# Kernel tuning notes

Measured on AMD Instinct MI355X. Metric: run time of the kernel, lower is better.

The kernel has to match this reference:

```python
"""Hybrid parallel-branch backbone for a flow-matching generator over latent tokens.

Each of DEPTH layers is one sandwich-normalised, adaLN-modulated mixer sub-layer. Three token
mixers run in parallel on the same modulated RMS-normalised input, all fed by ONE combined
input projection whose columns are partitioned among:
  (A) FNet-style 2-D Fourier mixing over (positions, group channels), 4 channel groups,
  (B) bidirectional grouped-query attention with per-head q/k RMSNorm and 2-D axial rotary
      positions, swept in 128-query blocks,
  (C) LFM2-style short gated convolution  B * conv3(C * W_in x),
 plus a SiLU gate path per branch (Mamba-block style widening) and per-channel sigmoid merge
 gates (one per branch). Branches are projected to D_MODEL, merged by the sigmoid gates, and
 passed through one output projection; post-RMSNorm times the adaLN gate is added to the residual.
Context tokens form an un-noised prefix that passes through the same weights, modulated by c_ctx;
context tokens read only context tokens, latent tokens attend to latent + all context keys in one
softmax; Fourier and convolution mixers treat the two streams as separate sequences.

Inputs: x (BATCH, SEQ, D_MODEL), c (BATCH, D_MODEL), ctx (BATCH, CTX_LEN, D_MODEL), c_ctx (D_MODEL,),
per-layer parameters stacked on a leading DEPTH axis.
Output: latent stream (BATCH, SEQ, D_MODEL).
"""
import jax, jax.numpy as jnp
from jax import lax
import numpy as np

D_MODEL = 2048
BATCH = 1
SEQ = 8192
DEPTH = 4

CTX_LEN = 256
GRID_W = 64

HEAD_DIM = 128
N_HEADS = D_MODEL // HEAD_DIM
N_KV_HEADS = N_HEADS // 4
ATTN_DIM = N_HEADS * HEAD_DIM
KV_DIM = N_KV_HEADS * HEAD_DIM
Q_BLOCK = 128
ROPE_THETA = 10000.0

F_GROUPS = 4
F_DIM = D_MODEL // 2
F_GROUP_DIM = F_DIM // F_GROUPS

CONV_DIM = D_MODEL // 2
CONV_WIDTH = 3

N_BRANCH = 3
EPS = 1e-6

IN_SIZES = (
    ATTN_DIM,
    KV_DIM,
    KV_DIM,
    ATTN_DIM,
    F_DIM,
    F_DIM,
    CONV_DIM,
    CONV_DIM,
    CONV_DIM,
    CONV_DIM,
    N_BRANCH * D_MODEL,
)
IN_COLS = int(sum(IN_SIZES))
IN_OFFSETS = tuple(int(v) for v in np.cumsum(IN_SIZES)[:-1])
KV_START = ATTN_DIM
KV_END = ATTN_DIM + 2 * KV_DIM


def rmsnorm(x, g):
    xf = x.astype(jnp.float32)
    y = xf * lax.rsqrt(jnp.mean(xf * xf, axis=-1, keepdims=True) + EPS)
    return (y * g.astype(jnp.float32)).astype(x.dtype)


def rope_axis(x, pos):
    n = x.shape[-1]
    half = n // 2
    freqs = ROPE_THETA ** (-jnp.arange(half, dtype=jnp.float32) / half)
    ang = pos.astype(jnp.float32)[:, None] * freqs[None, :]
    cos = jnp.cos(ang)[None, :, None, :]
    sin = jnp.sin(ang)[None, :, None, :]
    xf = x.astype(jnp.float32)
    x1, x2 = xf[..., :half], xf[..., half:]
    out = jnp.concatenate([x1 * cos - x2 * sin, x1 * sin + x2 * cos], axis=-1)
    return out.astype(x.dtype)


def rope_2d(x, row, col):
    h = HEAD_DIM // 2
    return jnp.concatenate([rope_axis(x[..., :h], row), rope_axis(x[..., h:], col)], axis=-1)


def attend(q, k, v):
    b, sq, _, dh = q.shape
    g = N_HEADS // N_KV_HEADS
    nb = sq // Q_BLOCK
    scale = 1.0 / float(np.sqrt(dh))
    qb = q.reshape(b, nb, Q_BLOCK, N_KV_HEADS, g, dh).transpose(1, 0, 3, 4, 2, 5)
    kt = k.transpose(0, 2, 1, 3)
    vt = v.transpose(0, 2, 1, 3)

    def block(qi):
        s = jnp.einsum('bkgqd,bkld->bkgql', qi, kt).astype(jnp.float32) * scale
        p = jax.nn.softmax(s, axis=-1).astype(vt.dtype)
        return jnp.einsum('bkgql,bkld->bkgqd', p, vt)

    o = lax.map(block, qb)
    return o.transpose(1, 0, 4, 2, 3, 5).reshape(b, sq, N_HEADS * dh)


def fourier_mix(u):
    b, s, _ = u.shape
    ug = u.reshape(b, s, F_GROUPS, F_GROUP_DIM).astype(jnp.float32)
    y = jnp.fft.fft2(ug, axes=(1, 3), norm="ortho").real
    return y.reshape(b, s, F_DIM).astype(u.dtype)


def short_conv(u, w, bias):
    up = jnp.pad(u, ((0, 0), (1, 1), (0, 0)))
    return up[:, :-2] * w[0] + up[:, 1:-1] * w[1] + up[:, 2:] * w[2] + bias


def heads_qk(q, k, qn, kn):
    b, s, _ = q.shape
    q = rmsnorm(q.reshape(b, s, N_HEADS, HEAD_DIM), qn)
    k = rmsnorm(k.reshape(b, s, N_KV_HEADS, HEAD_DIM), kn)
    return q, k


def merge_branches(attn, ag, fx, fg, cx, cb, cc, cg, ml,
                   w_attn_o, w_f_mix, w_f_o, conv_w, conv_b, w_conv_o, w_out):
    silu = jax.nn.silu
    y_a = (attn * silu(ag)) @ w_attn_o
    y_f = ((fourier_mix(fx) @ w_f_mix) * silu(fg)) @ w_f_o
    y_c = (cb * short_conv(cc * cx, conv_w, conv_b) * silu(cg)) @ w_conv_o
    g = jax.nn.sigmoid(ml.astype(jnp.float32)).astype(ml.dtype)
    g = g.reshape(ml.shape[:-1] + (N_BRANCH, D_MODEL))
    m = g[..., 0, :] * y_a + g[..., 1, :] * y_f + g[..., 2, :] * y_c
    return m @ w_out


def setup_inputs(seed: int = 0) -> dict:
    key = jax.random.key(seed)
    ks = jax.random.split(key, 20)
    f32 = jnp.float32
    D = D_MODEL

    def nrm(k, shape, scale):
        return jax.random.normal(k, shape, f32) * scale

    return {
        "x": nrm(ks[0], (BATCH, SEQ, D), 1.0),
        "c": nrm(ks[1], (BATCH, D), 1.0),
        "ctx": nrm(ks[2], (BATCH, CTX_LEN, D), 1.0),
        "c_ctx": nrm(ks[3], (D,), 1.0),
        "w_mod": nrm(ks[4], (DEPTH, D, 3 * D), 0.5 * D ** -0.5),
        "b_mod": nrm(ks[5], (DEPTH, 3 * D), 0.01),
        "g_pre": 1.0 + nrm(ks[6], (DEPTH, D), 0.01),
        "g_post": 1.0 + nrm(ks[7], (DEPTH, D), 0.01),
        "w_in": nrm(ks[8], (DEPTH, D, IN_COLS), D ** -0.5),
        "q_norm": 1.0 + nrm(ks[9], (DEPTH, HEAD_DIM), 0.01),
        "k_norm": 1.0 + nrm(ks[10], (DEPTH, HEAD_DIM), 0.01),
        "w_attn_o": nrm(ks[11], (DEPTH, ATTN_DIM, D), ATTN_DIM ** -0.5),
        "w_f_mix": nrm(ks[12], (DEPTH, F_DIM, F_DIM), F_DIM ** -0.5),
        "w_f_o": nrm(ks[13], (DEPTH, F_DIM, D), F_DIM ** -0.5),
        "conv_w": nrm(ks[14], (DEPTH, CONV_WIDTH, CONV_DIM), CONV_WIDTH ** -0.5),
        "conv_b": nrm(ks[15], (DEPTH, CONV_DIM), 0.01),
        "w_conv_o": nrm(ks[16], (DEPTH, CONV_DIM, D), CONV_DIM ** -0.5),
        "w_out": nrm(ks[17], (DEPTH, D, D), D ** -0.5),
    }


def reference(x, c, ctx, c_ctx, w_mod, b_mod, g_pre, g_post, w_in, q_norm, k_norm,
              w_attn_o, w_f_mix, w_f_o, conv_w, conv_b, w_conv_o, w_out):
    S = x.shape[1]
    ROWS = S // GRID_W
    row = jnp.repeat(jnp.arange(ROWS, dtype=jnp.int32), GRID_W, total_repeat_length=S)
    col = jnp.tile(jnp.arange(GRID_W, dtype=jnp.int32), ROWS)

    sc_lat = jax.nn.silu(c)
    sc_ctx = jax.nn.silu(c_ctx)[None]
    h_ctx_stream = ctx

    for l in range(DEPTH):
        last = l == DEPTH - 1
        mod = sc_lat @ w_mod[l] + b_mod[l]
        shift, scale, gate = jnp.split(mod, 3, axis=-1)
        mod_c = sc_ctx @ w_mod[l] + b_mod[l]
        shift_c, scale_c, gate_c = jnp.split(mod_c, 3, axis=-1)

        h = rmsnorm(x, g_pre[l]) * (1.0 + scale[:, None, :]) + shift[:, None, :]
        hc = rmsnorm(h_ctx_stream, g_pre[l]) * (1.0 + scale_c[:, None, :]) + shift_c[:, None, :]

        q, k, v, ag, fx, fg, cx, cb, cc, cg, ml = jnp.split(h @ w_in[l], IN_OFFSETS, axis=-1)
        q, k = heads_qk(q, k, q_norm[l], k_norm[l])
        q = rope_2d(q, row, col)
        k = rope_2d(k, row, col)
        v = v.reshape(v.shape[0], S, N_KV_HEADS, HEAD_DIM)

        if last:
            kv_c = hc @ w_in[l][:, KV_START:KV_END]
            k_c, v_c = jnp.split(kv_c, 2, axis=-1)
            k_c = rmsnorm(k_c.reshape(k_c.shape[0], CTX_LEN, N_KV_HEADS, HEAD_DIM), k_norm[l])
        else:
            (q_c, k_c, v_c, ag_c, fx_c, fg_c, cx_c, cb_c, cc_c, cg_c, ml_c) = jnp.split(
                hc @ w_in[l], IN_OFFSETS, axis=-1)
            q_c, k_c = heads_qk(q_c, k_c, q_norm[l], k_norm[l])
        v_c = v_c.reshape(v_c.shape[0], CTX_LEN, N_KV_HEADS, HEAD_DIM)

        k_all = jnp.concatenate([jnp.broadcast_to(k_c, (k.shape[0],) + k_c.shape[1:]), k], axis=1)
        v_all = jnp.concatenate([jnp.broadcast_to(v_c, (v.shape[0],) + v_c.shape[1:]), v], axis=1)
        attn = attend(q, k_all, v_all)
        out = merge_branches(attn, ag, fx, fg, cx, cb, cc, cg, ml,
                             w_attn_o[l], w_f_mix[l], w_f_o[l], conv_w[l], conv_b[l],
                             w_conv_o[l], w_out[l])

        if not last:
            attn_c = attend(q_c, k_c, v_c)
            out_c = merge_branches(attn_c, ag_c, fx_c, fg_c, cx_c, cb_c, cc_c, cg_c, ml_c,
                                   w_attn_o[l], w_f_mix[l], w_f_o[l], conv_w[l], conv_b[l],
                                   w_conv_o[l], w_out[l])
            h_ctx_stream = h_ctx_stream + gate_c[:, None, :] * rmsnorm(out_c, g_post[l])

        x = x + gate[:, None, :] * rmsnorm(out, g_post[l])

    return x
```

## Files before the change

kernel.hip:

```cpp
#include <hip/hip_runtime.h>
#include <hip/hip_cooperative_groups.h>
#include <cstdio>
#include <cstdint>
namespace cg = cooperative_groups;

#define LAS __attribute__((address_space(3)))
typedef unsigned short bf16_t;
typedef short bf16x8 __attribute__((ext_vector_type(8)));
typedef short s16x4 __attribute__((ext_vector_type(4)));
typedef float f32x4 __attribute__((ext_vector_type(4)));
typedef float f32x16 __attribute__((ext_vector_type(16)));
typedef unsigned u32x4 __attribute__((ext_vector_type(4)));
typedef unsigned u32x2 __attribute__((ext_vector_type(2)));

constexpr int DM = 2048, SEQ = 8192, CTX = 256, ROWS = SEQ + CTX, DEPTH = 4, INC = 17408;
constexpr int OQ = 0, OKK = 2048, OV = 2560, OAG = 3072, OFX = 5120, OFG = 6144, OCX = 7168, OCB = 8192, OCC = 9216, OCG = 10240, OML = 11264;
constexpr float EPS = 1e-6f;
constexpr size_t APL = (size_t)(SEQ + CTX) * 2048, WPL = (size_t)2048 * 2048;
constexpr int CLD = 2048;
constexpr int MLD = 2048 + 64;
constexpr int ZCH = 32768 + 256;
constexpr int LDS_STAGE = 131072, LDS_BYTES = LDS_STAGE + 64;
constexpr int NTHREADS = 512;

// ... 111 lines not shown
    for (long it = gt; it < 2 * 512 * 32; it += gn) { const int which = (int)(it >> 14), rr = (int)(it & 16383), r = rr >> 5, s0 = (rr & 31) * 8, k = r & 255; const bool isin = r >= 256;
        bf16_t* A = (bf16_t*)(ws + (which ? WS_TCH : WS_ACTX)); const float sgn = (which && isin) ? -0.0625f : 0.0625f;
        float v[8];
#pragma unroll
        for (int j = 0; j < 8; ++j) { const int ph = (k * (s0 + j)) & 255; const float x = (float)ph * (1.0f / 256.0f); v[j] = (isin ? __builtin_amdgcn_sinf(x) : __builtin_amdgcn_cosf(x)) * sgn; }
        u32x4 w; w.x = cvtpk(v[0], v[1]); w.y = cvtpk(v[2], v[3]); w.z = cvtpk(v[4], v[5]); w.w = cvtpk(v[6], v[7]);
        *(u32x4*)(A + (size_t)r * 256 + s0) = w; }
    for (long it = gt; it < 128 * 32; it += gn) { const int pos = (int)(it >> 5), i = (int)(it & 31);
        const float freq = exp2f(-(float)i * (13.287712379549449f / 32.0f));
        const float ang = (float)pos * freq;
        double rev = (double)ang * 0.15915494309189535; rev -= floor(rev);
        const float xr = (float)rev;
        float2 cs; cs.x = __builtin_amdgcn_cosf(xr); cs.y = __builtin_amdgcn_sinf(xr);
        ((float2*)(ws + WS_ROPE))[it] = cs; }
    { f32x4* xs = (f32x4*)(ws + WS_XS); const f32x4* cx = (const f32x4*)p.in[I_CTX]; const f32x4* xx = (const f32x4*)p.in[I_X];
      const long nc = (long)CTX * DM / 4, nt = (long)ROWS * DM / 4;
      for (long it = gt; it < nt; it += gn) xs[it] = (it < nc) ? cx[it] : xx[it - nc]; }
}

__device__ __forceinline__ void rownorm_phase(const Params& p, int l) {
    int tid_ = threadIdx.x; asm volatile("" : "+v"(tid_));
    const int tid = tid_, lane = tid & 63, wid = tid >> 6;
    unsigned char* ws = p.ws;
    const int gw = blockIdx.x * 8 + wid, nw = gridDim.x * 8;
    const float* mod = (const float*)(ws + WS_MOD);
    for (int row = gw; row < ROWS; row += nw) {
        const int isctx = row < CTX ? 1 : 0;
        if (l == 4 && isctx) continue;
        float* xrow = (float*)(ws + WS_XS) + (size_t)row * DM;
        f32x4 xv[8];
#pragma unroll
        for (int i = 0; i < 8; ++i) xv[i] = *(const f32x4*)(xrow + lane * 4 + i * 256);
        if (l > 0) {
            const bf16_t* orow = (const bf16_t*)(ws + WS_OUTB) + (size_t)row * DM;
            f32x4 ov[8]; float ss = 0.f;
#pragma unroll
            for (int i = 0; i < 8; ++i) {
                if (isctx) { const float* pp = (const float*)(ws + WS_OUTP) + (size_t)row * DM + lane * 4 + i * 256;
                    ov[i] = (*(const f32x4*)pp + *(const f32x4*)(pp + (size_t)CTX * DM)) + (*(const f32x4*)(pp + (size_t)2 * CTX * DM) + *(const f32x4*)(pp + (size_t)3 * CTX * DM)); }
                else { const u32x2 w = *(const u32x2*)(orow + lane * 4 + i * 256); ov[i] = (f32x4){bflo(w.x), bfhi(w.x), bflo(w.y), bfhi(w.y)}; }
                ss += ov[i][0] * ov[i][0] + ov[i][1] * ov[i][1] + ov[i][2] * ov[i][2] + ov[i][3] * ov[i][3]; }
            ss = wave_sum(ss);
            const float rstd = rsqrtf(ss * (1.0f / DM) + EPS);
            const float* gate = mod + (size_t)((l - 1) * 2 + isctx) * 6144 + 4096;
            const float* gpost = p.in[I_GPOST] + (size_t)(l - 1) * DM;
#pragma unroll
            for (int i = 0; i < 8; ++i) { const f32x4 g = *(const f32x4*)(gate + lane * 4 + i * 256), gp = *(const f32x4*)(gpost + lane * 4 + i * 256);
                xv[i] = xv[i] + g * ((ov[i] * rstd) * gp); }
            if (l == 4) { float* orow2 = p.out + (size_t)(row - CTX) * DM;
#pragma unroll
                for (int i = 0; i < 8; ++i) *(f32x4*)(orow2 + lane * 4 + i * 256) = xv[i];
                continue; }
#pragma unroll
            for (int i = 0; i < 8; ++i) *(f32x4*)(xrow + lane * 4 + i * 256) = xv[i];
        }
        float ss = 0.f;
#pragma unroll
        for (int i = 0; i < 8; ++i) ss += xv[i][0] * xv[i][0] + xv[i][1] * xv[i][1] + xv[i][2] * xv[i][2] + xv[i][3] * xv[i][3];
        ss = wave_sum(ss);
        const float rstd = rsqrtf(ss * (1.0f / DM) + EPS);
        const float* ml = mod + (size_t)(l * 2 + isctx) * 6144;
        const float* gpre = p.in[I_GPRE] + (size_t)l * DM;
        bf16_t* hrow = (bf16_t*)(ws + WS_H) + (size_t)row * DM;
#pragma unroll
        for (int i = 0; i < 8; ++i) { const int c = lane * 4 + i * 256;
            const f32x4 sh = *(const f32x4*)(ml + c), scl = *(const f32x4*)(ml + 2048 + c), gp = *(const f32x4*)(gpre + c);
            const f32x4 hv = ((xv[i] * rstd) * gp) * (1.0f + scl) + sh;
            u32x2 w; w.x = cvtpk(hv[0], hv[1]); w.y = cvtpk(hv[2], hv[3]);
            *(u32x2*)(hrow + c) = w; }
    }
}

__device__ __forceinline__ void ew_phase(const Params& p, int l) {
// ... 43 lines not shown
        bf16_t* Acat = (bf16_t*)(ws + WS_ACAT);
        const float* cw = p.in[I_CW] + (size_t)l * 3 * 1024; const float* cbias = p.in[I_CB] + (size_t)l * 1024;
        for (long it = gt; it < (long)(ROWS / 4) * 128; it += gn) { const int row0 = (int)(it >> 7) * 4, c0 = (int)(it & 127) * 8;
            const bf16_t* pr = P + (size_t)row0 * INC;
            const bool hp = (row0 != 0) && (row0 != CTX), hn = (row0 + 4 != CTX) && (row0 + 4 != ROWS);
            const u32x4 z = {0u, 0u, 0u, 0u};
            u32x4 xv[6], kv[6], bb[4], gg[4];
            xv[0] = hp ? *(const u32x4*)(pr - INC + OCX + c0) : z; kv[0] = hp ? *(const u32x4*)(pr - INC + OCC + c0) : z;
#pragma unroll
            for (int r = 0; r < 4; ++r) { xv[r + 1] = *(const u32x4*)(pr + (size_t)r * INC + OCX + c0); kv[r + 1] = *(const u32x4*)(pr + (size_t)r * INC + OCC + c0);
                bb[r] = *(const u32x4*)(pr + (size_t)r * INC + OCB + c0); gg[r] = *(const u32x4*)(pr + (size_t)r * INC + OCG + c0); }
            xv[5] = hn ? *(const u32x4*)(pr + (size_t)4 * INC + OCX + c0) : z; kv[5] = hn ? *(const u32x4*)(pr + (size_t)4 * INC + OCC + c0) : z;
            float w0[8], w1[8], w2[8], bs[8];
#pragma unroll
            for (int j = 0; j < 8; ++j) { w0[j] = cw[c0 + j]; w1[j] = cw[1024 + c0 + j]; w2[j] = cw[2048 + c0 + j]; bs[j] = cbias[c0 + j]; }
            float uu[6][8];
#pragma unroll
            for (int r = 0; r < 6; ++r)
#pragma unroll
                for (int q = 0; q < 4; ++q) { uu[r][2 * q] = bflo(xv[r][q]) * bflo(kv[r][q]); uu[r][2 * q + 1] = bfhi(xv[r][q]) * bfhi(kv[r][q]); }
#pragma unroll
            for (int r = 0; r < 4; ++r) { float res[8];
#pragma unroll
                for (int q = 0; q < 4; ++q) {
                    { const int j = 2 * q; const float cv = uu[r][j] * w0[j] + uu[r + 1][j] * w1[j] + uu[r + 2][j] * w2[j] + bs[j]; res[j] = bflo(bb[r][q]) * cv * siluf_(bflo(gg[r][q])); }
                    { const int j = 2 * q + 1; const float cv = uu[r][j] * w0[j] + uu[r + 1][j] * w1[j] + uu[r + 2][j] * w2[j] + bs[j]; res[j] = bfhi(bb[r][q]) * cv * siluf_(bfhi(gg[r][q])); } }
                u32x4 w; w.x = cvtpk(res[0], res[1]); w.y = cvtpk(res[2], res[3]); w.z = cvtpk(res[4], res[5]); w.w = cvtpk(res[6], res[7]);
                *(u32x4*)(Acat + 2 * APL + (size_t)(row0 + r) * CLD + c0) = w; }
        }
    }
}

constexpr int BM = 256, BK = 64, HALF = 128, HTB = HALF * BK * 2;
__device__ __forceinline__ int lds_byte(int r, int c) { const int st = (r >> 4) * 2 + (c >> 5), rr = r & 15, cc = c & 31, ob = rr * 64 + cc * 2; return st * 1024 + (ob ^ (((ob >> 9) & 1) << 5)); }
__device__ __forceinline__ void stage_rc(int b, int& R, int& C) { const int st = b / 1024, sb = b % 1024, swz = sb ^ (((sb >> 9) & 1) << 5); R = (st >> 1) * 16 + swz / 64; C = (st & 1) * 32 + (swz % 64) / 2; }
__device__ __forceinline__ int perm32(int rho) { const int n = rho >> 4, i = rho & 15; return 8 * (i >> 2) + 4 * n + (i & 3); }

enum { G_FOLD = 0, G_IN, G_XT, G_F1, G_F2, G_DFTC, G_MIX, G_MERGE, G_OUT, G_MERGEC };
enum { M_BF16 = 0, M_MIX, M_MERGE0, M_MERGE1, M_MERGE2, M_F32, M_F1, M_F2, M_MG0, M_MG1, M_MG2 };
struct Unit { const char* a; const char* b; char* o; const char* aux; char* m; int nt, mode, ldo; };

__device__ __forceinline__ void static_order(int w, int nM, int nN, int& pm, int& pn) {
    const int nwg = nM * nN, q = nwg / 8, r = nwg % 8, xcd = w % 8, off = w / 8;
    const int wg = (xcd < r ? xcd * (q + 1) : r * (q + 1) + (xcd - r) * q) + off;
    const int nig = 8 * nN, gid = wg / nig, fm = gid * 8, gsz = (nM - fm) < 8 ? (nM - fm) : 8;
    pm = fm + ((wg % nig) % gsz); pn = (wg % nig) / gsz;
}

__device__ __forceinline__ bool get_unit(int gid, int l, int i, unsigned char* ws, Unit& u) {
    const int G = gridDim.x, c = blockIdx.x;
    u.aux = nullptr; u.m = nullptr;
    switch (gid) {
    case G_FOLD: { const int L = i * G + c; if (L >= 128) return false;
        const int ll = L >> 5, g = (L >> 3) & 3, pm = (L >> 1) & 3, pnn = L & 1;
        u.a = (const char*)(ws + WS_WMIXR + ll * SZ_WMIXR) + ((size_t)pm * 256 * 1024 + g * 256) * 2;
        u.b = (const char*)(ws + WS_TCH) + (size_t)pnn * 256 * 256 * 2;
        u.o = (char*)(ws + WS_WMIX + ll * SZ_WMIX) + ((size_t)pm * 256 * 2048 + pnn * 1024 + g * 256) * 2;
        u.nt = 4; u.mode = M_BF16; u.ldo = 2048; return true; }
    case G_IN: { const int L = i * G + c; if (L >= 2116) return false;
        if (L < 2112) { int pm, pn; static_order(L, 33, 64, pm, pn); const int pnp = pn < 20 ? pn : pn + 4;
            u.a = (const char*)(ws + WS_H) + (size_t)pm * 256 * DM * 2;
            u.b = (const char*)(ws + WS_WINT + l * SZ_WINT) + (size_t)pnp * 256 * DM * 2;
            u.o = (char*)(ws + WS_P) + ((size_t)pm * 256 * INC + pnp * 256) * 2; u.ldo = INC; }
        else { const int pm = L - 2112;
            u.a = (const char*)(ws + WS_WINT + l * SZ_WINT) + (size_t)(OFX + pm * 256) * DM * 2;
            u.b = (const char*)(ws + WS_H);
// ... 20 lines not shown
        u.o = (char*)(ws + WS_PQ) + ((size_t)pm * 1024 + pn * 256) * 2;
        u.nt = 4; u.mode = M_BF16; u.ldo = 2048; return true; }
    case G_MIX: { const int L = i * G + (G - 1 - c); if (L >= 132) return false; const int pm = L >> 2, pn = L & 3;
        u.a = (const char*)(ws + WS_PQ) + (size_t)pm * 256 * 2048 * 2;
        u.b = (const char*)(ws + WS_WMIX + l * SZ_WMIX) + (size_t)pn * 256 * 2048 * 2;
        u.aux = (const char*)(ws + WS_P) + ((size_t)pm * 256 * INC + OFG + pn * 256) * 2;
        u.o = (char*)(ws + WS_ACAT) + (APL + (size_t)pm * 256 * CLD + pn * 256) * 2;
        u.nt = 32; u.mode = M_MIX; u.ldo = CLD; return true; }
    case G_MERGE: {
        if (i < 3) { const int T = c, sub = i; if (T >= 256) return false;
            int pm, pn; static_order(T, 32, 8, pm, pn); pm += 1;
            u.a = (const char*)(ws + WS_ACAT) + ((size_t)sub * APL + (size_t)pm * 256 * CLD) * 2;
            u.b = (const char*)(ws + WS_WCAT + l * SZ_WCAT) + ((size_t)sub * WPL + (size_t)pn * 256 * CLD) * 2;
            u.aux = (const char*)(ws + WS_P) + ((size_t)pm * 256 * INC + OML + sub * 2048 + pn * 256) * 2;
            u.m = (char*)(ws + WS_MBUF) + ((size_t)pm * 256 * MLD + pn * 256) * 4;
            u.o = (char*)(ws + WS_MB) + ((size_t)pm * 256 * 2048 + pn * 256) * 2;
            u.nt = sub == 0 ? 32 : 16; u.mode = M_MG0 + sub; u.ldo = 2048; return true; }
        return false; }
    case G_MERGEC: {
        if (i == 0 && l < DEPTH - 1 && c >= G - 64) { const int pc = c - (G - 64), pn = pc >> 3, q = pc & 7;
            const int sub = q < 4 ? 0 : (q < 6 ? 1 : 2), kcol = q < 4 ? q * 512 : (q < 6 ? (q - 4) * 512 : (q - 6) * 512);
            u.a = (const char*)(ws + WS_ACAT) + ((size_t)sub * APL + kcol) * 2;
            u.b = (const char*)(ws + WS_WCAT + l * SZ_WCAT) + ((size_t)sub * WPL + (size_t)pn * 256 * CLD + kcol) * 2;
            u.aux = (const char*)(ws + WS_P) + ((size_t)OML + sub * 2048 + pn * 256) * 2;
            u.m = (char*)(ws + WS_MP) + ((size_t)q * CTX * MLD + pn * 256) * 4;
            u.o = nullptr; u.nt = 8; u.mode = M_MERGE0; u.ldo = 2048; return true; }
        return false; }
    case G_OUT: {
        const int piece = l >> 4; l &= 15;
        if (i != 0) return false;
        if (!piece) { if (c >= 256) return false; int pm, pn; static_order(c, 32, 8, pm, pn); pm += 1;
            u.a = (const char*)(ws + WS_MB) + (size_t)pm * 256 * 2048 * 2;
            u.b = (const char*)(ws + WS_WOUT + l * SZ_WOUT) + (size_t)pn * 256 * 2048 * 2;
            u.o = (char*)(ws + WS_OUTB) + ((size_t)pm * 256 * 2048 + pn * 256) * 2;
            u.nt = 32; u.mode = M_BF16; u.ldo = 2048; return true; }
        if (l < DEPTH - 1 && c >= G - 32) { const int pc = c - (G - 32), pn = pc >> 2, kp = pc & 3;
            u.a = (const char*)(ws + WS_MB) + (size_t)kp * 512 * 2;
            u.b = (const char*)(ws + WS_WOUT + l * SZ_WOUT) + ((size_t)pn * 256 * 2048 + kp * 512) * 2;
            u.o = (char*)(ws + WS_OUTP) + ((size_t)kp * CTX * 2048 + pn * 256) * 4;
            u.nt = 8; u.mode = M_F32; u.ldo = 2048; return true; }
        return false; }
    }
    return false;
}

__device__ __forceinline__ void epilogue(const f32x4 (&acc)[2][2][4][2], const Unit& u, int wr, int wc, int fr, int fq) {
    unsigned r0 = wr * 64 + fr, c0 = wc * 32 + 8 * fq;
    asm volatile("" : "+v"(r0), "+v"(c0));
    if (u.mode == M_BF16) {
        const unsigned base = (r0 * (unsigned)u.ldo + c0) * 2u;
#pragma unroll
        for (int ai = 0; ai < 2; ++ai)
#pragma unroll
            for (int m = 0; m < 4; ++m) { char* rowp = u.o + (size_t)(ai * HALF + m * 16) * u.ldo * 2;
#pragma unroll
                for (int bj = 0; bj < 2; ++bj) { const f32x4 v0 = acc[ai][bj][m][0], v1 = acc[ai][bj][m][1];
                    u32x4 w; w.x = cvtpk(v0[0], v0[1]); w.y = cvtpk(v0[2], v0[3]); w.z = cvtpk(v1[0], v1[1]); w.w = cvtpk(v1[2], v1[3]);
                    *(u32x4*)(rowp + base + bj * HALF * 2) = w; } }
    } else if (u.mode == M_MIX) {
        const unsigned base = (r0 * (unsigned)u.ldo + c0) * 2u, abase = (r0 * (unsigned)INC + c0) * 2u;
#pragma unroll
        for (int ai = 0; ai < 2; ++ai)
#pragma unroll
            for (int m = 0; m < 4; ++m) { char* rowp = u.o + (size_t)(ai * HALF + m * 16) * u.ldo * 2; const char* ap = u.aux + (size_t)(ai * HALF + m * 16) * INC * 2;
#pragma unroll
                for (int bj = 0; bj < 2; ++bj) { const f32x4 v0 = acc[ai][bj][m][0], v1 = acc[ai][bj][m][1]; const u32x4 g = *(const u32x4*)(ap + abase + bj * HALF * 2);
                    u32x4 w; w.x = cvtpk(v0[0] * siluf_(bflo(g.x)), v0[1] * siluf_(bfhi(g.x))); w.y = cvtpk(v0[2] * siluf_(bflo(g.y)), v0[3] * siluf_(bfhi(g.y)));
                    w.z = cvtpk(v1[0] * siluf_(bflo(g.z)), v1[1] * siluf_(bfhi(g.z))); w.w = cvtpk(v1[2] * siluf_(bflo(g.w)), v1[3] * siluf_(bfhi(g.w)));
                    *(u32x4*)(rowp + base + bj * HALF * 2) = w; }
                if (m & 1) __builtin_amdgcn_sched_barrier(0); }
    } else if (u.mode == M_F32) {
        const unsigned base = (r0 * (unsigned)u.ldo + c0) * 4u;
#pragma unroll
        for (int ai = 0; ai < 2; ++ai)
#pragma unroll
            for (int m = 0; m < 4; ++m) { char* rowp = u.o + (size_t)(ai * HALF + m * 16) * u.ldo * 4;
#pragma unroll
                for (int bj = 0; bj < 2; ++bj) { *(f32x4*)(rowp + base + bj * HALF * 4) = acc[ai][bj][m][0]; *(f32x4*)(rowp + base + bj * HALF * 4 + 16) = acc[ai][bj][m][1]; } }
    } else if (u.mode == M_MG0 || u.mode == M_MG1) {
    } else if (u.mode == M_MG2) {
        const unsigned abase = (r0 * (unsigned)INC + c0) * 2u, obase = (r0 * 2048u + c0) * 2u;
#pragma unroll
        for (int ai = 0; ai < 2; ++ai)
#pragma unroll
            for (int m = 0; m < 4; ++m) { const int rr = ai * HALF + m * 16; const char* ap = u.aux + (size_t)rr * INC * 2; char* rowp = u.o + (size_t)rr * 2048 * 2;
#pragma unroll
                for (int bj = 0; bj < 2; ++bj) { f32x4 v0 = acc[ai][bj][m][0], v1 = acc[ai][bj][m][1]; const u32x4 g = *(const u32x4*)(ap + abase + bj * HALF * 2);
                    v0[0] *= sigmoidf_(bflo(g.x)); v0[1] *= sigmoidf_(bfhi(g.x)); v0[2] *= sigmoidf_(bflo(g.y)); v0[3] *= sigmoidf_(bfhi(g.y));
                    v1[0] *= sigmoidf_(bflo(g.z)); v1[1] *= sigmoidf_(bfhi(g.z)); v1[2] *= sigmoidf_(bflo(g.w)); v1[3] *= sigmoidf_(bfhi(g.w));
                    u32x4 w; w.x = cvtpk(v0[0], v0[1]); w.y = cvtpk(v0[2], v0[3]); w.z = cvtpk(v1[0], v1[1]); w.w = cvtpk(v1[2], v1[3]); *(u32x4*)(rowp + obase + bj * HALF * 2) = w; }
                if (m == 3) __builtin_amdgcn_sched_barrier(0); }
    } else if (u.mode == M_F1) {
        const int s2 = u.ldo;
        const unsigned kb0 = (c0 >> 1);
        float tc[2][4], ts[2][4];
#pragma unroll
        for (int bj = 0; bj < 2; ++bj)
#pragma unroll
            for (int j = 0; j < 4; ++j) { const float x = (float)((bj * 64 + kb0 + j) * s2) * (1.0f / 8192.0f); tc[bj][j] = __builtin_amdgcn_cosf(x); ts[bj][j] = __builtin_amdgcn_sinf(x); }
        const unsigned base = r0 * (unsigned)ZCH + kb0 * 256u;
#pragma unroll
        for (int ai = 0; ai < 2; ++ai)
#pragma unroll
            for (int m = 0; m < 4; ++m) { char* rowp = u.o + (size_t)(ai * HALF + m * 16) * ZCH;
#pragma unroll
                for (int bj = 0; bj < 2; ++bj) { const f32x4 v0 = acc[ai][bj][m][0], v1 = acc[ai][bj][m][1];
                    const float zr[4] = {v0[0], v0[2], v1[0], v1[2]}, zi[4] = {v0[1], v0[3], v1[1], v1[3]};
#pragma unroll
                    for (int j = 0; j < 4; ++j) { const float pr = zr[j] * tc[bj][j] + zi[j] * ts[bj][j], pi = zi[j] * tc[bj][j] - zr[j] * ts[bj][j];
                        *(unsigned*)(rowp + base + (bj * 64 + j) * 256) = cvtpk(pr, pi); } } }
    } else if (u.mode == M_F2) {
        const unsigned fr_ = r0 & 15u, wr_ = r0 >> 6;
        const unsigned base = ((128u * fr_) * 2048u + wr_ * 1024u + c0) * 2u;
#pragma unroll
        for (int ai = 0; ai < 2; ++ai)
#pragma unroll
            for (int m = 0; m < 4; ++m) { char* rowp = u.o + (size_t)(ai + 2048 * m) * 2048 * 2;
#pragma unroll
                for (int bj = 0; bj < 2; ++bj) { const f32x4 v0 = acc[ai][bj][m][0], v1 = acc[ai][bj][m][1];
                    u32x4 w; w.x = cvtpk(v0[0], v0[1]); w.y = cvtpk(v0[2], v0[3]); w.z = cvtpk(v1[0], v1[1]); w.w = cvtpk(v1[2], v1[3]);
                    *(u32x4*)(rowp + base + bj * HALF * 2) = w; } }
    } else {
        const unsigned abase = (r0 * (unsigned)INC + c0) * 2u, mbase = (r0 * (unsigned)MLD + c0) * 4u;
#pragma unroll
        for (int ai = 0; ai < 2; ++ai)
#pragma unroll
            for (int m = 0; m < 4; ++m) { const int rr = ai * HALF + m * 16; const char* ap = u.aux + (size_t)rr * INC * 2; char* mp = u.m + (size_t)rr * MLD * 4;
#pragma unroll
                for (int bj = 0; bj < 2; ++bj) { f32x4 v0 = acc[ai][bj][m][0], v1 = acc[ai][bj][m][1]; const u32x4 g = *(const u32x4*)(ap + abase + bj * HALF * 2);
                    v0[0] *= sigmoidf_(bflo(g.x)); v0[1] *= sigmoidf_(bfhi(g.x)); v0[2] *= sigmoidf_(bflo(g.y)); v0[3] *= sigmoidf_(bfhi(g.y));
                    v1[0] *= sigmoidf_(bflo(g.z)); v1[1] *= sigmoidf_(bfhi(g.z)); v1[2] *= sigmoidf_(bflo(g.w)); v1[3] *= sigmoidf_(bfhi(g.w));
                    *(f32x4*)(mp + mbase + bj * HALF * 4) = v0; *(f32x4*)(mp + mbase + bj * HALF * 4 + 16) = v1; }
                if (m & 1) __builtin_amdgcn_sched_barrier(0); }
    }
}

__device__ __forceinline__ void rescale_or_reset(f32x4 (&acc)[2][2][4][2], const Unit& u, int wr, int wc, int fr, int fq) {
    const unsigned msk = (u.mode == M_MG0 || u.mode == M_MG1) ? 0xffffffffu : 0u;
    unsigned r0 = wr * 64 + fr, c0 = wc * 32 + 8 * fq;
    asm volatile("" : "+v"(r0), "+v"(c0));
    const unsigned abase = (r0 * (unsigned)INC + c0) * 2u;
#pragma unroll
    for (int ai = 0; ai < 2; ++ai)
#pragma unroll
        for (int m = 0; m < 4; ++m) { const char* ap = u.aux + (size_t)(ai * HALF + m * 16) * INC * 2;
#pragma unroll
            for (int bj = 0; bj < 2; ++bj) {
                const u32x4 ga = *(const u32x4*)(ap + abase + bj * HALF * 2), gb = *(const u32x4*)(ap + abase + bj * HALF * 2 + 4096);
                const unsigned wa[4] = {ga.x, ga.y, ga.z, ga.w}, wb[4] = {gb.x, gb.y, gb.z, gb.w};
                float f[8];
#pragma unroll
                for (int e = 0; e < 4; ++e) {
                    const float rl = (1.0f + __expf(-bflo(wb[e]))) * __builtin_amdgcn_rcpf(1.0f + __expf(-bflo(wa[e])));
                    const float rh = (1.0f + __expf(-bfhi(wb[e]))) * __builtin_amdgcn_rcpf(1.0f + __expf(-bfhi(wa[e])));
                    f[2 * e] = __uint_as_float(__float_as_uint(rl) & msk); f[2 * e + 1] = __uint_as_float(__float_as_uint(rh) & msk); }
                acc[ai][bj][m][0] *= (f32x4){f[0], f[1], f[2], f[3]}; acc[ai][bj][m][1] *= (f32x4){f[4], f[5], f[6], f[7]};
            }
            if (m & 1) __builtin_amdgcn_sched_barrier(0);
        }
}

__device__ __forceinline__ void gemm_phase(LAS unsigned char* lds, int gid, int l, unsigned char* ws) {
    int tid_ = threadIdx.x; asm volatile("" : "+v"(tid_));
    const int tid = tid_, wid = __builtin_amdgcn_readfirstlane(tid >> 6), lane = tid & 63, wr = wid >> 2, wc = wid & 3, fr = lane & 15, fq = lane >> 4;
    int lda, ldb;
    int ldbv = 0;
    switch (gid) { case G_FOLD: lda = 1024; ldb = 256; break; case G_IN: lda = 2048; ldb = 2048; break; case G_XT: lda = 2048; ldb = 2048; ldbv = 64 * 2048; break;
                   case G_F1: lda = ROWS; ldb = 128; break; case G_F2: lda = 256; ldb = ZCH / 2; break;
                   case G_DFTC: lda = 256; ldb = ROWS; break; case G_MIX: lda = 2048; ldb = 2048; break; case G_MERGE: case G_MERGEC: lda = CLD; ldb = CLD; break; default: lda = 2048; ldb = 2048; break; }
    if (ldbv == 0) ldbv = ldb;
    Unit cur, nxt; int ui = 0;
    if (!get_unit(gid, l, 0, ws, cur)) return;
    unsigned voffA[2], voffB[2];
#pragma unroll
    for (int i = 0; i < 2; ++i) { int R, C; stage_rc(tid * 16 + i * 8192, R, C); const int Rb = (R & ~31) + perm32(R & 31);
        voffA[i] = (unsigned)(R * lda + C) * 2u; voffB[i] = (unsigned)(Rb * ldbv + C) * 2u; }
    const size_t kstep = (size_t)(BK * 2);
    const size_t hstepA = (size_t)HALF * lda * 2, hstepB = (gid == G_XT) ? (size_t)ldb * 2 : (size_t)HALF * ldb * 2;
    const unsigned ldsw = (unsigned)wid * 1024u;
    const int aoff = lds_byte(wr * 64 + fr, fq * 8), boff = lds_byte(wc * 32 + fr, fq * 8);
#define PG8_SA(b, h) (((b) * 2 + (h)) * HTB)
#define PG8_SB(b, h) ((4 + (b) * 2 + (h)) * HTB)
#define PG8_STAGE(bufoff, gbase, voff) do { _Pragma("unroll") for (int _i = 0; _i < 2; ++_i) \
        __builtin_amdgcn_global_load_lds((const unsigned*)((const char*)(gbase) + (voff)[_i]), (LAS unsigned*)(lds + (bufoff) + ldsw + _i * 8192), 16, 0, 0); } while (0)
#define PG8_LDA(dst, b, h) do { _Pragma("unroll") for (int m = 0; m < 4; ++m) _Pragma("unroll") for (int k = 0; k < 2; ++k) dst[m][k] = *(const LAS bf16x8*)(lds + PG8_SA(b, h) + aoff + m * 2048 + k * 1024); } while (0)
#define PG8_LDB(dst, b, h) do { _Pragma("unroll") for (int n = 0; n < 2; ++n) _Pragma("unroll") for (int k = 0; k < 2; ++k) dst[n][k] = *(const LAS bf16x8*)(lds + PG8_SB(b, h) + boff + n * 2048 + k * 1024); } while (0)
#define PG8_MMA(ai, bj, At, Bt) do { __builtin_amdgcn_s_setprio(1); _Pragma("unroll") for (int m = 0; m < 4; ++m) _Pragma("unroll") for (int n = 0; n < 2; ++n) _Pragma("unroll") for (int k = 0; k < 2; ++k) \
        acc[ai][bj][m][n] = __builtin_amdgcn_mfma_f32_16x16x32_bf16(Bt[n][k], At[m][k], acc[ai][bj][m][n], 0, 0, 0); __builtin_amdgcn_s_setprio(0); } while (0)
#define PG8_WAIT_V(n) asm volatile("s_waitcnt vmcnt(" #n ")" ::: "memory")
#define PG8_WAIT_L(n) asm volatile("s_waitcnt lgkmcnt(" #n ")" ::: "memory")
#define PG8_BAR __builtin_amdgcn_s_barrier()
#define PG8_SCHED __builtin_amdgcn_sched_barrier(0)
    f32x4 acc[2][2][4][2];
#pragma unroll
    for (int a = 0; a < 2; ++a)
#pragma unroll
        for (int b = 0; b < 2; ++b)
#pragma unroll
            for (int m = 0; m < 4; ++m)
#pragma unroll
                for (int n = 0; n < 2; ++n) acc[a][b][m][n] = (f32x4){0.f, 0.f, 0.f, 0.f};
    bf16x8 At[4][2], B0[2][2], B1[2][2];
    const char* cA = cur.a; const char* cB = cur.b;
    PG8_STAGE(PG8_SB(0, 0), cB, voffB); PG8_STAGE(PG8_SA(0, 0), cA, voffA); PG8_STAGE(PG8_SB(0, 1), cB + hstepB, voffB); PG8_STAGE(PG8_SA(0, 1), cA + hstepA, voffA);
    if (wr == 1) PG8_BAR;
    PG8_WAIT_V(4); PG8_BAR;
    PG8_STAGE(PG8_SB(1, 0), cB + kstep, voffB); PG8_STAGE(PG8_SA(1, 0), cA + kstep, voffA); PG8_STAGE(PG8_SB(1, 1), cB + hstepB + kstep, voffB);
    PG8_WAIT_V(6); PG8_BAR;
    for (;;) {
        const bool has_next = get_unit(gid, l, ui + 1, ws, nxt);
        const char* nA = has_next ? nxt.a : cA; const char* nB = has_next ? nxt.b : cB;
// ... 389 lines not shown
```

Measured before the change: 7.194 ms.

## Interleave GEMM B-tile column mapping, write output projection in fp32, prefetch epilogue gates

Changes how each wave's B-operand rows map to output columns: instead of two 128-column halves, each wave now covers a contiguous 64-column span made of two 32-column chunks. The B staging offsets, half-step strides and epilogue column offsets are updated to match, with a special mapping for the XT transform. The output projection now stores fp32 instead of bf16, so the row-norm phase reads fp32 directly, which doubles that buffer's traffic but removes a rounding step. The MIX and MG2 epilogues batch their gate loads ahead of the math to overlap memory latency.

After: 7.108 ms. About the same (-1.2%).

```diff
diff --git a/kernel.hip b/kernel.hip
--- a/kernel.hip
+++ b/kernel.hip
@@ -167,13 +167,13 @@
 #pragma unroll
         for (int i = 0; i < 8; ++i) xv[i] = *(const f32x4*)(xrow + lane * 4 + i * 256);
         if (l > 0) {
-            const bf16_t* orow = (const bf16_t*)(ws + WS_OUTB) + (size_t)row * DM;
+            const float* orow = (const float*)(ws + WS_OUTB) + (size_t)row * DM;
             f32x4 ov[8]; float ss = 0.f;
 #pragma unroll
             for (int i = 0; i < 8; ++i) {
                 if (isctx) { const float* pp = (const float*)(ws + WS_OUTP) + (size_t)row * DM + lane * 4 + i * 256;
                     ov[i] = (*(const f32x4*)pp + *(const f32x4*)(pp + (size_t)CTX * DM)) + (*(const f32x4*)(pp + (size_t)2 * CTX * DM) + *(const f32x4*)(pp + (size_t)3 * CTX * DM)); }
-                else { const u32x2 w = *(const u32x2*)(orow + lane * 4 + i * 256); ov[i] = (f32x4){bflo(w.x), bfhi(w.x), bflo(w.y), bfhi(w.y)}; }
+                else ov[i] = *(const f32x4*)(orow + lane * 4 + i * 256);
                 ss += ov[i][0] * ov[i][0] + ov[i][1] * ov[i][1] + ov[i][2] * ov[i][2] + ov[i][3] * ov[i][3]; }
             ss = wave_sum(ss);
             const float rstd = rsqrtf(ss * (1.0f / DM) + EPS);
@@ -283,6 +283,7 @@
 }
 
 constexpr int BM = 256, BK = 64, HALF = 128, HTB = HALF * BK * 2;
+constexpr int BJC = 32;
 __device__ __forceinline__ int lds_byte(int r, int c) { const int st = (r >> 4) * 2 + (c >> 5), rr = r & 15, cc = c & 31, ob = rr * 64 + cc * 2; return st * 1024 + (ob ^ (((ob >> 9) & 1) << 5)); }
 __device__ __forceinline__ void stage_rc(int b, int& R, int& C) { const int st = b / 1024, sb = b % 1024, swz = sb ^ (((sb >> 9) & 1) << 5); R = (st >> 1) * 16 + swz / 64; C = (st & 1) * 32 + (swz % 64) / 2; }
 __device__ __forceinline__ int perm32(int rho) { const int n = rho >> 4, i = rho & 15; return 8 * (i >> 2) + 4 * n + (i & 3); }
@@ -369,8 +370,8 @@
         if (!piece) { if (c >= 256) return false; int pm, pn; static_order(c, 32, 8, pm, pn); pm += 1;
             u.a = (const char*)(ws + WS_MB) + (size_t)pm * 256 * 2048 * 2;
             u.b = (const char*)(ws + WS_WOUT + l * SZ_WOUT) + (size_t)pn * 256 * 2048 * 2;
-            u.o = (char*)(ws + WS_OUTB) + ((size_t)pm * 256 * 2048 + pn * 256) * 2;
-            u.nt = 32; u.mode = M_BF16; u.ldo = 2048; return true; }
+            u.o = (char*)(ws + WS_OUTB) + ((size_t)pm * 256 * 2048 + pn * 256) * 4;
+            u.nt = 32; u.mode = M_F32; u.ldo = 2048; return true; }
         if (l < DEPTH - 1 && c >= G - 32) { const int pc = c - (G - 32), pn = pc >> 2, kp = pc & 3;
             u.a = (const char*)(ws + WS_MB) + (size_t)kp * 512 * 2;
             u.b = (const char*)(ws + WS_WOUT + l * SZ_WOUT) + ((size_t)pn * 256 * 2048 + kp * 512) * 2;
@@ -382,7 +383,7 @@
 }
 
 __device__ __forceinline__ void epilogue(const f32x4 (&acc)[2][2][4][2], const Unit& u, int wr, int wc, int fr, int fq) {
-    unsigned r0 = wr * 64 + fr, c0 = wc * 32 + 8 * fq;
+    unsigned r0 = wr * 64 + fr, c0 = wc * 64 + 8 * fq;
     asm volatile("" : "+v"(r0), "+v"(c0));
     if (u.mode == M_BF16) {
         const unsigned base = (r0 * (unsigned)u.ldo + c0) * 2u;
@@ -393,19 +394,26 @@
 #pragma unroll
                 for (int bj = 0; bj < 2; ++bj) { const f32x4 v0 = acc[ai][bj][m][0], v1 = acc[ai][bj][m][1];
                     u32x4 w; w.x = cvtpk(v0[0], v0[1]); w.y = cvtpk(v0[2], v0[3]); w.z = cvtpk(v1[0], v1[1]); w.w = cvtpk(v1[2], v1[3]);
-                    *(u32x4*)(rowp + base + bj * HALF * 2) = w; } }
+                    *(u32x4*)(rowp + base + bj * BJC * 2) = w; } }
     } else if (u.mode == M_MIX) {
         const unsigned base = (r0 * (unsigned)u.ldo + c0) * 2u, abase = (r0 * (unsigned)INC + c0) * 2u;
 #pragma unroll
-        for (int ai = 0; ai < 2; ++ai)
-#pragma unroll
-            for (int m = 0; m < 4; ++m) { char* rowp = u.o + (size_t)(ai * HALF + m * 16) * u.ldo * 2; const char* ap = u.aux + (size_t)(ai * HALF + m * 16) * INC * 2;
-#pragma unroll
-                for (int bj = 0; bj < 2; ++bj) { const f32x4 v0 = acc[ai][bj][m][0], v1 = acc[ai][bj][m][1]; const u32x4 g = *(const u32x4*)(ap + abase + bj * HALF * 2);
-                    u32x4 w; w.x = cvtpk(v0[0] * siluf_(bflo(g.x)), v0[1] * siluf_(bfhi(g.x))); w.y = cvtpk(v0[2] * siluf_(bflo(g.y)), v0[3] * siluf_(bfhi(g.y)));
-                    w.z = cvtpk(v1[0] * siluf_(bflo(g.z)), v1[1] * siluf_(bfhi(g.z))); w.w = cvtpk(v1[2] * siluf_(bflo(g.w)), v1[3] * siluf_(bfhi(g.w)));
-                    *(u32x4*)(rowp + base + bj * HALF * 2) = w; }
-                if (m & 1) __builtin_amdgcn_sched_barrier(0); }
+        for (int ai = 0; ai < 2; ++ai) {
+            u32x4 g[4][2];
+#pragma unroll
+            for (int m = 0; m < 4; ++m)
+#pragma unroll
+                for (int bj = 0; bj < 2; ++bj) g[m][bj] = *(const u32x4*)(u.aux + (size_t)(ai * HALF + m * 16) * INC * 2 + abase + bj * BJC * 2);
+            __builtin_amdgcn_sched_barrier(0);
+#pragma unroll
+            for (int m = 0; m < 4; ++m) { char* rowp = u.o + (size_t)(ai * HALF + m * 16) * u.ldo * 2;
+#pragma unroll
+                for (int bj = 0; bj < 2; ++bj) { const f32x4 v0 = acc[ai][bj][m][0], v1 = acc[ai][bj][m][1]; const u32x4 gg = g[m][bj];
+                    u32x4 w; w.x = cvtpk(v0[0] * siluf_(bflo(gg.x)), v0[1] * siluf_(bfhi(gg.x))); w.y = cvtpk(v0[2] * siluf_(bflo(gg.y)), v0[3] * siluf_(bfhi(gg.y)));
+                    w.z = cvtpk(v1[0] * siluf_(bflo(gg.z)), v1[1] * siluf_(bfhi(gg.z))); w.w = cvtpk(v1[2] * siluf_(bflo(gg.w)), v1[3] * siluf_(bfhi(gg.w)));
+                    *(u32x4*)(rowp + base + bj * BJC * 2) = w; } }
+            __builtin_amdgcn_sched_barrier(0);
+        }
     } else if (u.mode == M_F32) {
         const unsigned base = (r0 * (unsigned)u.ldo + c0) * 4u;
 #pragma unroll
@@ -413,20 +421,27 @@
 #pragma unroll
             for (int m = 0; m < 4; ++m) { char* rowp = u.o + (size_t)(ai * HALF + m * 16) * u.ldo * 4;
 #pragma unroll
-                for (int bj = 0; bj < 2; ++bj) { *(f32x4*)(rowp + base + bj * HALF * 4) = acc[ai][bj][m][0]; *(f32x4*)(rowp + base + bj * HALF * 4 + 16) = acc[ai][bj][m][1]; } }
+                for (int bj = 0; bj < 2; ++bj) { *(f32x4*)(rowp + base + bj * BJC * 4) = acc[ai][bj][m][0]; *(f32x4*)(rowp + base + bj * BJC * 4 + 16) = acc[ai][bj][m][1]; } }
     } else if (u.mode == M_MG0 || u.mode == M_MG1) {
     } else if (u.mode == M_MG2) {
         const unsigned abase = (r0 * (unsigned)INC + c0) * 2u, obase = (r0 * 2048u + c0) * 2u;
 #pragma unroll
-        for (int ai = 0; ai < 2; ++ai)
-#pragma unroll
-            for (int m = 0; m < 4; ++m) { const int rr = ai * HALF + m * 16; const char* ap = u.aux + (size_t)rr * INC * 2; char* rowp = u.o + (size_t)rr * 2048 * 2;
-#pragma unroll
-                for (int bj = 0; bj < 2; ++bj) { f32x4 v0 = acc[ai][bj][m][0], v1 = acc[ai][bj][m][1]; const u32x4 g = *(const u32x4*)(ap + abase + bj * HALF * 2);
-                    v0[0] *= sigmoidf_(bflo(g.x)); v0[1] *= sigmoidf_(bfhi(g.x)); v0[2] *= sigmoidf_(bflo(g.y)); v0[3] *= sigmoidf_(bfhi(g.y));
-                    v1[0] *= sigmoidf_(bflo(g.z)); v1[1] *= sigmoidf_(bfhi(g.z)); v1[2] *= sigmoidf_(bflo(g.w)); v1[3] *= sigmoidf_(bfhi(g.w));
-                    u32x4 w; w.x = cvtpk(v0[0], v0[1]); w.y = cvtpk(v0[2], v0[3]); w.z = cvtpk(v1[0], v1[1]); w.w = cvtpk(v1[2], v1[3]); *(u32x4*)(rowp + obase + bj * HALF * 2) = w; }
-                if (m == 3) __builtin_amdgcn_sched_barrier(0); }
+        for (int ai = 0; ai < 2; ++ai) {
+            u32x4 g[4][2];
+#pragma unroll
+            for (int m = 0; m < 4; ++m)
+#pragma unroll
+                for (int bj = 0; bj < 2; ++bj) g[m][bj] = *(const u32x4*)(u.aux + (size_t)(ai * HALF + m * 16) * INC * 2 + abase + bj * BJC * 2);
+            __builtin_amdgcn_sched_barrier(0);
+#pragma unroll
+            for (int m = 0; m < 4; ++m) { char* rowp = u.o + (size_t)(ai * HALF + m * 16) * 2048 * 2;
+#pragma unroll
+                for (int bj = 0; bj < 2; ++bj) { f32x4 v0 = acc[ai][bj][m][0], v1 = acc[ai][bj][m][1]; const u32x4 gg = g[m][bj];
+                    v0[0] *= sigmoidf_(bflo(gg.x)); v0[1] *= sigmoidf_(bfhi(gg.x)); v0[2] *= sigmoidf_(bflo(gg.y)); v0[3] *= sigmoidf_(bfhi(gg.y));
+                    v1[0] *= sigmoidf_(bflo(gg.z)); v1[1] *= sigmoidf_(bfhi(gg.z)); v1[2] *= sigmoidf_(bflo(gg.w)); v1[3] *= sigmoidf_(bfhi(gg.w));
+                    u32x4 w; w.x = cvtpk(v0[0], v0[1]); w.y = cvtpk(v0[2], v0[3]); w.z = cvtpk(v1[0], v1[1]); w.w = cvtpk(v1[2], v1[3]); *(u32x4*)(rowp + obase + bj * BJC * 2) = w; } }
+            __builtin_amdgcn_sched_barrier(0);
+        }
     } else if (u.mode == M_F1) {
         const int s2 = u.ldo;
         const unsigned kb0 = (c0 >> 1);
@@ -434,7 +449,7 @@
 #pragma unroll
         for (int bj = 0; bj < 2; ++bj)
 #pragma unroll
-            for (int j = 0; j < 4; ++j) { const float x = (float)((bj * 64 + kb0 + j) * s2) * (1.0f / 8192.0f); tc[bj][j] = __builtin_amdgcn_cosf(x); ts[bj][j] = __builtin_amdgcn_sinf(x); }
+            for (int j = 0; j < 4; ++j) { const float x = (float)((bj * 16 + kb0 + j) * s2) * (1.0f / 8192.0f); tc[bj][j] = __builtin_amdgcn_cosf(x); ts[bj][j] = __builtin_amdgcn_sinf(x); }
         const unsigned base = r0 * (unsigned)ZCH + kb0 * 256u;
 #pragma unroll
         for (int ai = 0; ai < 2; ++ai)
@@ -445,7 +460,7 @@
                     const float zr[4] = {v0[0], v0[2], v1[0], v1[2]}, zi[4] = {v0[1], v0[3], v1[1], v1[3]};
 #pragma unroll
                     for (int j = 0; j < 4; ++j) { const float pr = zr[j] * tc[bj][j] + zi[j] * ts[bj][j], pi = zi[j] * tc[bj][j] - zr[j] * ts[bj][j];
-                        *(unsigned*)(rowp + base + (bj * 64 + j) * 256) = cvtpk(pr, pi); } } }
+                        *(unsigned*)(rowp + base + (bj * 16 + j) * 256) = cvtpk(pr, pi); } } }
     } else if (u.mode == M_F2) {
         const unsigned fr_ = r0 & 15u, wr_ = r0 >> 6;
         const unsigned base = ((128u * fr_) * 2048u + wr_ * 1024u + c0) * 2u;
@@ -456,7 +471,7 @@
 #pragma unroll
                 for (int bj = 0; bj < 2; ++bj) { const f32x4 v0 = acc[ai][bj][m][0], v1 = acc[ai][bj][m][1];
                     u32x4 w; w.x = cvtpk(v0[0], v0[1]); w.y = cvtpk(v0[2], v0[3]); w.z = cvtpk(v1[0], v1[1]); w.w = cvtpk(v1[2], v1[3]);
-                    *(u32x4*)(rowp + base + bj * HALF * 2) = w; } }
+                    *(u32x4*)(rowp + base + bj * BJC * 2) = w; } }
     } else {
         const unsigned abase = (r0 * (unsigned)INC + c0) * 2u, mbase = (r0 * (unsigned)MLD + c0) * 4u;
 #pragma unroll
@@ -464,17 +479,17 @@
 #pragma unroll
             for (int m = 0; m < 4; ++m) { const int rr = ai * HALF + m * 16; const char* ap = u.aux + (size_t)rr * INC * 2; char* mp = u.m + (size_t)rr * MLD * 4;
 #pragma unroll
-                for (int bj = 0; bj < 2; ++bj) { f32x4 v0 = acc[ai][bj][m][0], v1 = acc[ai][bj][m][1]; const u32x4 g = *(const u32x4*)(ap + abase + bj * HALF * 2);
+                for (int bj = 0; bj < 2; ++bj) { f32x4 v0 = acc[ai][bj][m][0], v1 = acc[ai][bj][m][1]; const u32x4 g = *(const u32x4*)(ap + abase + bj * BJC * 2);
                     v0[0] *= sigmoidf_(bflo(g.x)); v0[1] *= sigmoidf_(bfhi(g.x)); v0[2] *= sigmoidf_(bflo(g.y)); v0[3] *= sigmoidf_(bfhi(g.y));
                     v1[0] *= sigmoidf_(bflo(g.z)); v1[1] *= sigmoidf_(bfhi(g.z)); v1[2] *= sigmoidf_(bflo(g.w)); v1[3] *= sigmoidf_(bfhi(g.w));
-                    *(f32x4*)(mp + mbase + bj * HALF * 4) = v0; *(f32x4*)(mp + mbase + bj * HALF * 4 + 16) = v1; }
+                    *(f32x4*)(mp + mbase + bj * BJC * 4) = v0; *(f32x4*)(mp + mbase + bj * BJC * 4 + 16) = v1; }
                 if (m & 1) __builtin_amdgcn_sched_barrier(0); }
     }
 }
 
 __device__ __forceinline__ void rescale_or_reset(f32x4 (&acc)[2][2][4][2], const Unit& u, int wr, int wc, int fr, int fq) {
     const unsigned msk = (u.mode == M_MG0 || u.mode == M_MG1) ? 0xffffffffu : 0u;
-    unsigned r0 = wr * 64 + fr, c0 = wc * 32 + 8 * fq;
+    unsigned r0 = wr * 64 + fr, c0 = wc * 64 + 8 * fq;
     asm volatile("" : "+v"(r0), "+v"(c0));
     const unsigned abase = (r0 * (unsigned)INC + c0) * 2u;
 #pragma unroll
@@ -483,7 +498,7 @@
         for (int m = 0; m < 4; ++m) { const char* ap = u.aux + (size_t)(ai * HALF + m * 16) * INC * 2;
 #pragma unroll
             for (int bj = 0; bj < 2; ++bj) {
-                const u32x4 ga = *(const u32x4*)(ap + abase + bj * HALF * 2), gb = *(const u32x4*)(ap + abase + bj * HALF * 2 + 4096);
+                const u32x4 ga = *(const u32x4*)(ap + abase + bj * BJC * 2), gb = *(const u32x4*)(ap + abase + bj * BJC * 2 + 4096);
                 const unsigned wa[4] = {ga.x, ga.y, ga.z, ga.w}, wb[4] = {gb.x, gb.y, gb.z, gb.w};
                 float f[8];
 #pragma unroll
@@ -510,10 +525,11 @@
     if (!get_unit(gid, l, 0, ws, cur)) return;
     unsigned voffA[2], voffB[2];
 #pragma unroll
-    for (int i = 0; i < 2; ++i) { int R, C; stage_rc(tid * 16 + i * 8192, R, C); const int Rb = (R & ~31) + perm32(R & 31);
-        voffA[i] = (unsigned)(R * lda + C) * 2u; voffB[i] = (unsigned)(Rb * ldbv + C) * 2u; }
+    for (int i = 0; i < 2; ++i) { int R, C; stage_rc(tid * 16 + i * 8192, R, C); const int w_ = R >> 5, ip = perm32(R & 31);
+        const int Rb = (gid == G_XT) ? (4096 * (w_ & 1) + 64 * ip + (w_ >> 1)) : (64 * w_ + ip);
+        voffA[i] = (unsigned)(R * lda + C) * 2u; voffB[i] = (unsigned)(Rb * ldb + C) * 2u; }
     const size_t kstep = (size_t)(BK * 2);
-    const size_t hstepA = (size_t)HALF * lda * 2, hstepB = (gid == G_XT) ? (size_t)ldb * 2 : (size_t)HALF * ldb * 2;
+    const size_t hstepA = (size_t)HALF * lda * 2, hstepB = (gid == G_XT) ? (size_t)2048 * ldb * 2 : (size_t)32 * ldb * 2;
     const unsigned ldsw = (unsigned)wid * 1024u;
     const int aoff = lds_byte(wr * 64 + fr, fq * 8), boff = lds_byte(wc * 32 + fr, fq * 8);
 #define PG8_SA(b, h) (((b) * 2 + (h)) * HTB)
```
